# Kernel optimization log

Hardware: AMD Instinct MI355X
Metric: run time of the kernel (lower is better)

Reference implementation:

```python
"""Hybrid streaming-encoder trunk: 4 interleaved residual layers.

Layer i uses token mixer (i mod 2) alone: even layers use a multi-scale causal
pooling mixer (PoolFormer style), odd layers use chunked attention over a
9-chunk key band with a learned clipped relative-position bias and QK-norm
(streaming Conformer / U2 style). Every layer is followed by a gated MLP with a
causal depthwise convolution (width 3) between up-projection and activation.
All sub-layers are pre-RMSNorm residual branches.

Input  x: (BATCH, SEQ, D_MODEL) float32
Output y: (BATCH, SEQ, D_MODEL) float32
"""
import jax, jax.numpy as jnp
from jax import lax

D_MODEL = 1024
BATCH = 4
SEQ = 8192
DEPTH = 4

CHUNK = 64
N_MIXERS = 2
POOL_WINDOWS = (2, 4, 8, 16)
POOL_GROUPS = len(POOL_WINDOWS)
POOL_GW = D_MODEL // POOL_GROUPS
N_HEADS = 16
HEAD_DIM = D_MODEL // N_HEADS
LEFT_CHUNKS = 8
BAND_CHUNKS = LEFT_CHUNKS + 1
BAND = BAND_CHUNKS * CHUNK
REL_CLIP = 256
D_FF = 2816
CONV_W = 3
N_A = (DEPTH + 1) // 2
N_B = DEPTH // 2
EPS = 1e-6


def rmsnorm(x, g):
    xf = x.astype(jnp.float32)
    y = xf * lax.rsqrt(jnp.mean(xf * xf, axis=-1, keepdims=True) + EPS)
    return (y * g.astype(jnp.float32)).astype(x.dtype)


def pool_mixer(h, w_pool, b_pool, scale):
    """h: (B,S,D). Per group g: trailing mean over POOL_WINDOWS[g] frames minus h,
    then a per-group linear map, bias and per-channel scale."""
    B, S, D = h.shape
    hf = h.astype(jnp.float32)
    csp = jnp.concatenate([jnp.zeros((B, 1, D), jnp.float32), jnp.cumsum(hf, axis=1)], axis=1)
    t = jnp.arange(S)
    outs = []
    for g, w in enumerate(POOL_WINDOWS):
        c = csp[:, :, g * POOL_GW:(g + 1) * POOL_GW]
        upper = c[:, 1:]
        lower = jnp.concatenate([jnp.zeros((B, w - 1, POOL_GW), jnp.float32), c[:, :S - w + 1]], axis=1)
        cnt = jnp.minimum(t + 1, w).astype(jnp.float32)[None, :, None]
        outs.append((upper - lower) / cnt)
    pooled = jnp.concatenate(outs, axis=-1)
    y = (pooled - hf).astype(h.dtype).reshape(B, S, POOL_GROUPS, POOL_GW)
    y = jnp.einsum('bsgc,gcd->bsgd', y, w_pool).reshape(B, S, D) + b_pool
    return y * scale


def head_rmsnorm(x, g):
    xf = x.astype(jnp.float32)
    y = xf * lax.rsqrt(jnp.mean(xf * xf, axis=-1, keepdims=True) + EPS)
    return (y * g.astype(jnp.float32)).astype(x.dtype)


def chunk_attention(h, w_qkv, q_norm, k_norm, rel_table, w_o):
    """Each frame attends to all frames of its own chunk and the previous
    LEFT_CHUNKS chunks; computed per query chunk against the gathered key band."""
    B, S, D = h.shape
    nc = S // CHUNK
    qkv = h @ w_qkv
    q, k, v = jnp.split(qkv, 3, axis=-1)
    q = head_rmsnorm(q.reshape(B, S, N_HEADS, HEAD_DIM), q_norm)
    k = head_rmsnorm(k.reshape(B, S, N_HEADS, HEAD_DIM), k_norm)
    v = v.reshape(B, S, N_HEADS, HEAD_DIM)
    q = q.reshape(B, nc, CHUNK, N_HEADS, HEAD_DIM)
    pad = jnp.zeros((B, LEFT_CHUNKS, CHUNK, N_HEADS, HEAD_DIM), k.dtype)
    kp = jnp.concatenate([pad, k.reshape(B, nc, CHUNK, N_HEADS, HEAD_DIM)], axis=1)
    vp = jnp.concatenate([pad, v.reshape(B, nc, CHUNK, N_HEADS, HEAD_DIM)], axis=1)
    rel = jnp.arange(CHUNK)[:, None] - jnp.arange(BAND)[None, :] + LEFT_CHUNKS * CHUNK
    idx = jnp.clip(rel, -REL_CLIP, REL_CLIP) + REL_CLIP
    bias = rel_table.astype(jnp.float32)[:, idx]
    band_chunk = jnp.repeat(jnp.arange(BAND_CHUNKS), CHUNK)
    scale = HEAD_DIM ** -0.5

    def one_chunk(c):
        qc = lax.dynamic_index_in_dim(q, c, axis=1, keepdims=False)
        kb = lax.dynamic_slice_in_dim(kp, c, BAND_CHUNKS, axis=1).reshape(B, BAND, N_HEADS, HEAD_DIM)
        vb = lax.dynamic_slice_in_dim(vp, c, BAND_CHUNKS, axis=1).reshape(B, BAND, N_HEADS, HEAD_DIM)
        s = jnp.einsum('bqhd,bkhd->bhqk', qc, kb).astype(jnp.float32) * scale + bias[None]
        valid = (band_chunk + c - LEFT_CHUNKS) >= 0
        s = jnp.where(valid[None, None, None, :], s, -1e30)
        p = jax.nn.softmax(s, axis=-1).astype(vb.dtype)
        return jnp.einsum('bhqk,bkhd->bqhd', p, vb)

    o = lax.map(one_chunk, jnp.arange(nc))
    o = jnp.transpose(o, (1, 0, 2, 3, 4)).reshape(B, S, D)
    return o @ w_o


def conv_ffn(h, w_gate, w_val, conv_w, conv_b, w_out):
    """out = (silu(causal_dwconv3(h W_gate)) * (h W_val)) W_out"""
    S = h.shape[1]
    a = h @ w_gate
    ap = jnp.pad(a, ((0, 0), (CONV_W - 1, 0), (0, 0)))
    a = ap[:, 0:S] * conv_w[0] + ap[:, 1:S + 1] * conv_w[1] + ap[:, 2:S + 2] * conv_w[2] + conv_b
    return (jax.nn.silu(a) * (h @ w_val)) @ w_out


def setup_inputs(seed: int = 0) -> dict:
    key = jax.random.key(seed)
    ks = jax.random.split(key, 16)
    f32 = jnp.float32
    D, F = D_MODEL, D_FF
    nrm = lambda k, shape, s: jax.random.normal(k, shape, f32) * s
    return {
        "x": nrm(ks[0], (BATCH, SEQ, D), 1.0),
        "mix_norm": 1.0 + nrm(ks[1], (DEPTH, D), 0.02),
        "ffn_norm": 1.0 + nrm(ks[2], (DEPTH, D), 0.02),
        "pool_w": nrm(ks[3], (N_A, POOL_GROUPS, POOL_GW, POOL_GW), POOL_GW ** -0.5),
        "pool_b": nrm(ks[4], (N_A, D), 0.02),
        "pool_scale": 1.0 + nrm(ks[5], (N_A, D), 0.1),
        "attn_wqkv": nrm(ks[6], (N_B, D, 3 * D), D ** -0.5),
        "attn_q_norm": 1.0 + nrm(ks[7], (N_B, HEAD_DIM), 0.02),
        "attn_k_norm": 1.0 + nrm(ks[8], (N_B, HEAD_DIM), 0.02),
        "attn_rel_bias": nrm(ks[9], (N_B, N_HEADS, 2 * REL_CLIP + 1), 0.1),
        "attn_wo": nrm(ks[10], (N_B, D, D), D ** -0.5),
        "ffn_w_gate": nrm(ks[11], (DEPTH, D, F), D ** -0.5),
        "ffn_w_val": nrm(ks[12], (DEPTH, D, F), D ** -0.5),
        "ffn_conv_w": nrm(ks[13], (DEPTH, CONV_W, F), CONV_W ** -0.5),
        "ffn_conv_b": nrm(ks[14], (DEPTH, F), 0.02),
        "ffn_w_out": nrm(ks[15], (DEPTH, F, D), F ** -0.5),
    }


def reference(x, mix_norm, ffn_norm, pool_w, pool_b, pool_scale, attn_wqkv, attn_q_norm,
              attn_k_norm, attn_rel_bias, attn_wo, ffn_w_gate, ffn_w_val, ffn_conv_w,
              ffn_conv_b, ffn_w_out):
    for i in range(DEPTH):
        h = rmsnorm(x, mix_norm[i])
        j = i // N_MIXERS
        if i % N_MIXERS == 0:
            x = x + pool_mixer(h, pool_w[j], pool_b[j], pool_scale[j])
        else:
            x = x + chunk_attention(h, attn_wqkv[j], attn_q_norm[j], attn_k_norm[j],
                                    attn_rel_bias[j], attn_wo[j])
        h = rmsnorm(x, ffn_norm[i])
        x = x + conv_ffn(h, ffn_w_gate[i], ffn_w_val[i], ffn_conv_w[i], ffn_conv_b[i], ffn_w_out[i])
    return x
```

## Files before the change

kernel.hip:

```cpp
#include <hip/hip_runtime.h>
#include <hip/hip_cooperative_groups.h>
#include <cstdio>
#include <cstdint>
namespace cg = cooperative_groups;

#define LAS __attribute__((address_space(3)))
typedef unsigned short bf16_t;
typedef short bf16x8 __attribute__((ext_vector_type(8)));
typedef short s16x4 __attribute__((ext_vector_type(4)));
typedef float f32x4 __attribute__((ext_vector_type(4)));
typedef float f32x2 __attribute__((ext_vector_type(2)));
typedef float f32x16 __attribute__((ext_vector_type(16)));
typedef unsigned u32x4 __attribute__((ext_vector_type(4)));
typedef unsigned u32x2 __attribute__((ext_vector_type(2)));
typedef _Float16 h2 __attribute__((ext_vector_type(2)));

constexpr int D = 1024, BATCH = 4, SEQ = 8192, DEPTH = 4, M = BATCH * SEQ, FF = 2816, NH = 16;
constexpr float EPS = 1e-6f;
constexpr float LOG2E = 1.4426950408889634f;

constexpr size_t MiB = 1u << 20;
constexpr size_t WS_POOLW = 0;
constexpr size_t WS_WQK   = 1 * MiB;
constexpr size_t WS_WVT   = 9 * MiB;
// ... 292 lines not shown
#pragma unroll
        for (int n = 0; n < 2; ++n)
#pragma unroll
            for (int q = 0; q < 2; ++q) { w0h[n][q] = (h2){(_Float16)w0[n][2 * q], (_Float16)w0[n][2 * q + 1]}; w1h[n][q] = (h2){(_Float16)w1[n][2 * q], (_Float16)w1[n][2 * q + 1]};
                w2h[n][q] = (h2){(_Float16)w2[n][2 * q], (_Float16)w2[n][2 * q + 1]}; bbh[n][q] = (h2){(_Float16)bb[n][2 * q], (_Float16)bb[n][2 * q + 1]}; }
        float rr[2][4];
#pragma unroll
        for (int ai = 0; ai < 2; ++ai)
#pragma unroll
            for (int m = 0; m < 4; ++m) rr[ai][m] = rs[ui * 256 + ai * 128 + wr * 64 + m * 16 + fr];
        if (fr >= 14) {
#pragma unroll
            for (int ai = 0; ai < 2; ++ai)
#pragma unroll
                for (int n = 0; n < 2; ++n) *(LAS f32x4*)(xch + ((ai * 2 + wr) * 4 + wc) * 64 + (fr - 14) * 32 + 8 * fq + 4 * n) = acc[ai][0][3][n] * rr[ai][3];
        }
        asm volatile("s_waitcnt lgkmcnt(0)" ::: "memory"); __builtin_amdgcn_s_barrier(); asm volatile("" ::: "memory");
#pragma unroll
        for (int ai = 0; ai < 2; ++ai) {
            f32x4 pv[2];
            if (ai == 0 && wr == 0) { pv[0] = (f32x4){0.f, 0.f, 0.f, 0.f}; pv[1] = pv[0]; }
            else { const int pai = (wr == 1) ? ai : ai - 1, pwr = wr ^ 1; const int xr = (fr >= 14) ? fr - 14 : 0;
#pragma unroll
                for (int n = 0; n < 2; ++n) pv[n] = *(const LAS f32x4*)(xch + ((pai * 2 + pwr) * 4 + wc) * 64 + xr * 32 + 8 * fq + 4 * n); }
            int t1p[2][2], t2p[2][2];
#pragma unroll
            for (int n = 0; n < 2; ++n)
#pragma unroll
                for (int q = 0; q < 2; ++q) { const int pb = __builtin_bit_cast(int, __builtin_amdgcn_cvt_pkrtz(pv[n][2 * q], pv[n][2 * q + 1]));
                    t1p[n][q] = __builtin_amdgcn_mov_dpp(pb, 0x121, 0xf, 0xf, true); t2p[n][q] = __builtin_amdgcn_mov_dpp(pb, 0x122, 0xf, 0xf, true); }
#pragma unroll
            for (int m = 0; m < 4; ++m) {
                const int rl = ai * 128 + wr * 64 + m * 16 + fr;
                f32x4 a[2], o[2];
#pragma unroll
                for (int n = 0; n < 2; ++n) {
                    a[n] = acc[ai][0][m][n] * rr[ai][m];
                    const f32x4 v = acc[ai][1][m][n] * rr[ai][m];
#pragma unroll
                    for (int q = 0; q < 2; ++q) {
                        const int xb = __builtin_bit_cast(int, __builtin_amdgcn_cvt_pkrtz(a[n][2 * q], a[n][2 * q + 1]));
                        const int t1 = __builtin_amdgcn_mov_dpp(xb, 0x121, 0xf, 0xf, true), t2 = __builtin_amdgcn_mov_dpp(xb, 0x122, 0xf, 0xf, true);
                        const h2 p1 = __builtin_bit_cast(h2, (fr == 0) ? t1p[n][q] : t1), p2 = __builtin_bit_cast(h2, (fr < 2) ? t2p[n][q] : t2), x2 = __builtin_bit_cast(h2, xb);
                        t1p[n][q] = t1; t2p[n][q] = t2;
                        const h2 c = p2 * w0h[n][q] + (p1 * w1h[n][q] + (x2 * w2h[n][q] + bbh[n][q]));
                        const h2 ea = c * (h2){(_Float16)(-LOG2E), (_Float16)(-LOG2E)};
                        h2 ex; ex.x = __builtin_exp2f16(ea.x); ex.y = __builtin_exp2f16(ea.y);
                        const h2 dn = ex + (h2){(_Float16)1.f, (_Float16)1.f};
                        h2 rc; rc.x = __builtin_amdgcn_rcph(dn.x); rc.y = __builtin_amdgcn_rcph(dn.y);
                        const h2 sg = c * rc;
                        o[n][2 * q] = (float)sg.x * v[2 * q]; o[n][2 * q + 1] = (float)sg.y * v[2 * q + 1];
                    }
                }
                u32x4 pk; pk.x = cvt_pk_bf16(o[0][0], o[0][1]); pk.y = cvt_pk_bf16(o[0][2], o[0][3]); pk.z = cvt_pk_bf16(o[1][0], o[1][1]); pk.w = cvt_pk_bf16(o[1][2], o[1][3]);
                *(u32x4*)(U + (size_t)(u.pm * 256 + rl) * FF + fcol) = pk;
                if (ai == 0 && m == 0 && wr == 0 && fr < 2) {
#pragma unroll
                    for (int n = 0; n < 2; ++n) { *(f32x4*)(topa + (size_t)(u.pm * 2 + fr) * FF + fcol + 4 * n) = a[n]; *(f32x4*)(topv + (size_t)(u.pm * 2 + fr) * FF + fcol + 4 * n) = acc[0][1][0][n] * rr[0][0]; }
                }
                if (ai == 1 && m == 3 && wr == 1 && fr >= 14) {
#pragma unroll
                    for (int n = 0; n < 2; ++n) *(f32x4*)(bot + (size_t)(u.pm * 2 + fr - 14) * FF + fcol + 4 * n) = a[n];
                }
            }
        }
    }
};
template <class Sched> __device__ __forceinline__ void conv_fixup(const Sched& S, bf16_t* U, const float* bot, const float* topa, const float* topv, const float* cw, const float* cb) {
    pg8::Unit u; int tid = threadIdx.x; asm volatile("" : "+v"(tid));
    constexpr int NIT = (FF + 511) / 512;
    for (int i = 0; S.next(i, u); ++i) {
        if ((u.pm & 31) == 0) continue;
        float v[NIT][10];
#pragma unroll
        for (int k = 0; k < NIT; ++k) {
            const int f = min(tid + 512 * k, FF - 1);
            v[k][0] = bot[(size_t)((u.pm - 1) * 2) * FF + f]; v[k][1] = bot[(size_t)((u.pm - 1) * 2 + 1) * FF + f];
            v[k][2] = topa[(size_t)(u.pm * 2) * FF + f]; v[k][3] = topa[(size_t)(u.pm * 2 + 1) * FF + f];
            v[k][4] = topv[(size_t)(u.pm * 2) * FF + f]; v[k][5] = topv[(size_t)(u.pm * 2 + 1) * FF + f];
            v[k][6] = cw[f]; v[k][7] = cw[FF + f]; v[k][8] = cw[2 * FF + f]; v[k][9] = cb[f];
        }
#pragma unroll
        for (int k = 0; k < NIT; ++k) {
            const int f = tid + 512 * k;
            const float c0 = v[k][0] * v[k][6] + v[k][1] * v[k][7] + v[k][2] * v[k][8] + v[k][9], c1 = v[k][1] * v[k][6] + v[k][2] * v[k][7] + v[k][3] * v[k][8] + v[k][9];
            const unsigned r0 = cvt_pk_bf16(silu_f(c0) * v[k][4], 0.f), r1 = cvt_pk_bf16(silu_f(c1) * v[k][5], 0.f);
            if (f < FF) { U[(size_t)(u.pm * 256) * FF + f] = (bf16_t)(r0 & 0xffffu); U[(size_t)(u.pm * 256 + 1) * FF + f] = (bf16_t)(r1 & 0xffffu); }
        }
    }
    asm volatile("s_waitcnt vmcnt(0)" ::: "memory");
    __syncthreads();
}

template <int MAXU, class Sched> __device__ __forceinline__ void fill_rstd(LAS float* rs, const float* ssqp, const Sched& S, bool by_pn) {
    pg8::Unit u0; int tid = threadIdx.x; asm volatile("" : "+v"(tid));
    if (S.next(0, u0)) {
        f32x4 a[MAXU], b[MAXU]; bool have[MAXU];
#pragma unroll
        for (int i = 0; i < MAXU; ++i) {
            pg8::Unit u; have[i] = S.next(i, u); if (!have[i]) u = u0;
            const int row = 256 * (by_pn ? u.pn : u.pm) + (tid >> 1);
            const f32x4* p = (const f32x4*)(ssqp + (size_t)row * 16 + (tid & 1) * 8);
            a[i] = p[0]; b[i] = p[1];
        }
#pragma unroll
        for (int i = 0; i < MAXU; ++i) {
            float s = (a[i][0] + a[i][1]) + (a[i][2] + a[i][3]) + (b[i][0] + b[i][1]) + (b[i][2] + b[i][3]);
            s += __shfl_xor(s, 1);
            if (have[i] && !(tid & 1)) rs[i * 256 + (tid >> 1)] = rsqrtf(s * (1.f / D) + EPS);
        }
    }
    __syncthreads();
}

__device__ __forceinline__ void transpose_item(const float* W, int ldn, int k0, int n0, const float* gk, bf16_t* WT, int ldk, int drow0, LAS float* scr, int lane, const float* gn = nullptr) {
    const float gnv = gn ? gn[lane & 31] : 1.f;
    float wv[32];
#pragma unroll
    for (int i = 0; i < 32; ++i) wv[i] = W[(size_t)(k0 + 2 * i + (lane >> 5)) * ldn + n0 + (lane & 31)];
#pragma unroll
    for (int i = 0; i < 32; ++i) { const int kk = 2 * i + (lane >> 5); float v = wv[i] * gnv; if (gk) v *= gk[k0 + kk]; scr[kk * 33 + (lane & 31)] = v; }
    asm volatile("s_waitcnt lgkmcnt(0)" ::: "memory");
    const int c = lane & 7;
#pragma unroll
    for (int j = 0; j < 4; ++j) { const int n = (lane >> 3) + 8 * j; const LAS float* s = scr + (8 * c) * 33 + n;
        u32x4 o; o.x = cvt_pk_bf16(s[0 * 33], s[1 * 33]); o.y = cvt_pk_bf16(s[2 * 33], s[3 * 33]); o.z = cvt_pk_bf16(s[4 * 33], s[5 * 33]); o.w = cvt_pk_bf16(s[6 * 33], s[7 * 33]);
        *(u32x4*)(WT + (size_t)(drow0 + n) * ldk + k0 + 8 * c) = o; }
    asm volatile("s_waitcnt lgkmcnt(0)" ::: "memory");
}

struct Params {
    const float* x; const float* mix_norm; const float* ffn_norm; const float* pool_w; const float* pool_b; const float* pool_scale;
    const float* wqkv; const float* q_norm; const float* k_norm; const float* rel_bias; const float* wo;
    const float* w_gate; const float* w_val; const float* conv_w; const float* conv_b; const float* w_out;
    float* out; unsigned char* ws;
};

__device__ __forceinline__ void convert_weights(const Params& p, LAS unsigned char* lds, int gw, int NGW, int wave, int lane) {
    LAS float* scr = (LAS float*)(lds + wave * 16384);
    constexpr int I_POOL = 2 * 4 * (4 * 8);
    constexpr int I_QKV = 2 * (16 * 96);
    constexpr int I_WO = 2 * (16 * 32);
    constexpr int I_UP = 4 * 2 * (16 * 88);
    constexpr int I_OUT = 4 * (44 * 32);
    constexpr int NITEMS = I_POOL + I_QKV + I_WO + I_UP + I_OUT;
    for (int it = gw; it < NITEMS; it += NGW) {
        int r = it;
        if (r < I_POOL) {
            const int jg = r / 32, q = r % 32, kb = q / 8, nb = q % 8;
            transpose_item(p.pool_w + (size_t)jg * 65536, 256, 64 * kb, 32 * nb, nullptr, (bf16_t*)(p.ws + WS_POOLW) + (size_t)(jg >> 2) * 1024 * 256, 256, (jg & 3) * 256 + 32 * nb, scr, lane, p.pool_scale + (size_t)(jg >> 2) * D + (jg & 3) * 256 + 32 * nb);
            continue; }
        r -= I_POOL;
        if (r < I_QKV) {
            const int j = r / 1536, q = r % 1536, kb = q / 96, nb = q % 96, n0 = 32 * nb;
            const float* W = p.wqkv + (size_t)j * D * 3 * D; const float* gk = p.mix_norm + (size_t)(2 * j + 1) * D;
            if (n0 < 2048) { const int pn = n0 >> 8, nl = n0 & 255, wc = nl >> 6, dd = nl & 63, bj = dd >> 5;
                transpose_item(W, 3 * D, 64 * kb, n0, gk, (bf16_t*)(p.ws + WS_WQK) + (size_t)j * 2048 * D, D, 256 * pn + 128 * bj + 32 * wc, scr, lane); }
            else transpose_item(W, 3 * D, 64 * kb, n0, gk, (bf16_t*)(p.ws + WS_WVT) + (size_t)j * D * D, D, n0 - 2048, scr, lane);
            continue; }
        r -= I_QKV;
        if (r < I_WO) {
            const int j = r / 512, q = r % 512, kb = q / 32, nb = q % 32;
            transpose_item(p.wo + (size_t)j * D * D, D, 64 * kb, 32 * nb, nullptr, (bf16_t*)(p.ws + WS_WO) + (size_t)j * D * D, D, 32 * nb, scr, lane);
            continue; }
        r -= I_WO;
        if (r < I_UP) {
            const int i = r / 2816, q = r % 2816, isval = q / 1408, q2 = q % 1408, kb = q2 / 88, nb = q2 % 88, f0 = 32 * nb;
            const float* W = (isval ? p.w_val : p.w_gate) + (size_t)i * D * FF;
            transpose_item(W, FF, 64 * kb, f0, p.ffn_norm + (size_t)i * D, (bf16_t*)(p.ws + WS_WUP) + (size_t)i * 5632 * D, D, 256 * (f0 >> 7) + 128 * isval + (f0 & 127), scr, lane);
            continue; }
        r -= I_UP;
        {
            const int i = r / 1408, q = r % 1408, kb = q / 32, nb = q % 32;
            transpose_item(p.w_out + (size_t)i * FF * D, D, 64 * kb, 32 * nb, nullptr, (bf16_t*)(p.ws + WS_WOUT) + (size_t)i * D * FF, FF, 32 * nb, scr, lane);
        }
    }
}

template <bool IN_BF16> __device__ __forceinline__ void pool_prep(const void* xin_, const float* g, bf16_t* Y, LAS unsigned char* lds, int vcu, int G) {
    const float* xin = (const float*)xin_; const bf16_t* xinb = (const bf16_t*)xin_;
    LAS float* hs = (LAS float*)lds;
    int tid = threadIdx.x; asm volatile("" : "+v"(tid));
    const int lane = tid & 63, wave = tid >> 6;
    constexpr int RUN = 128;
    for (int run = vcu; run < M / RUN; run += G) {
        for (int k = 0; k < RUN / 16; ++k) {
            const int T0 = run * RUN + k * 16, ts0 = T0 & (SEQ - 1);
            const int nrow = (k == 0) ? 31 : 16, rbase = (k == 0) ? T0 - 15 : T0;
            {
                f32x4 v[4][4];
#pragma unroll
                for (int q = 0; q < 4; ++q) {
                    const int i = wave + 8 * q; const bool ok = (i < nrow) && (((rbase + i) & (SEQ - 1)) <= ts0 + 15) ;
                    const size_t rowo = (size_t)((i < nrow && rbase + i >= 0 && !(ts0 == 0 && k == 0 && i < 15)) ? rbase + i : T0) * D;
                    if (q < 2 || k == 0) {
                        if (IN_BF16) { const u32x2* xr = (const u32x2*)(xinb + rowo) + lane;
#pragma unroll
                            for (int j = 0; j < 4; ++j) { const u32x2 wv = xr[64 * j]; v[q][j] = (f32x4){bf_lo(wv.x), bf_hi(wv.x), bf_lo(wv.y), bf_hi(wv.y)}; } }
                        else { const f32x4* xr = (const f32x4*)(xin + rowo) + lane;
#pragma unroll
                            for (int j = 0; j < 4; ++j) v[q][j] = xr[64 * j]; }
                    }
                    (void)ok;
                }
#pragma unroll
                for (int q = 0; q < 4; ++q) {
                    const int i = wave + 8 * q;
                    if (i < nrow && (q < 2 || k == 0)) {
                        const int row = rbase + i;
                        LAS f32x4* hrow = (LAS f32x4*)(hs + (row & 31) * 1024) + lane;
                        float s = 0.f;
#pragma unroll
                        for (int j = 0; j < 4; ++j) s += (v[q][j][0] * v[q][j][0] + v[q][j][1] * v[q][j][1]) + (v[q][j][2] * v[q][j][2] + v[q][j][3] * v[q][j][3]);
                        float rstd = rsqrtf(wave_sum(s) * (1.f / D) + EPS);
                        if (ts0 == 0 && k == 0 && i < 15) rstd = 0.f;
#pragma unroll
                        for (int j = 0; j < 4; ++j) { const f32x4 gg = *((const f32x4*)g + lane + 64 * j); hrow[64 * j] = v[q][j] * rstd * gg; }
                    }
                }
            }
            __syncthreads();
            {
                const int c = 2 * tid, grp = c >> 8, w = 2 << grp;
                const LAS f32x2* hc = (const LAS f32x2*)(hs + c);
                f32x2 s = (f32x2){0.f, 0.f};
                for (int kk = 1; kk < w; ++kk) s += hc[((T0 - kk) & 31) * 512];
#pragma unroll 4
                for (int r = 0; r < 16; ++r) {
                    const f32x2 hv = hc[((T0 + r) & 31) * 512];
                    s += hv;
                    const int cnt = min(ts0 + r + 1, w);
                    const float ic = 1.f / (float)cnt;
                    const f32x2 y = s * ic - hv;
                    *(unsigned*)(Y + (size_t)(T0 + r) * D + c) = cvt_pk_bf16(y[0], y[1]);
                    s -= hc[((T0 + r - (w - 1)) & 31) * 512];
                }
            }
            __syncthreads();
        }
    }
}

__device__ __forceinline__ void conv_phase(const bf16_t* Ab, bf16_t* UV, const float* cw, const float* cb, int gthread, int nthreads) {
    constexpr int VC = FF / 8, NRUN = (M / 16) * VC;
    for (int run = gthread; run < NRUN; run += nthreads) {
        const int rb = run / VC, vc = run % VC, R0 = rb * 16, f0 = vc * 8;
        float w0[8], w1[8], w2[8], bb[8];
#pragma unroll
        for (int h = 0; h < 2; ++h) {
            const f32x4 a = *(const f32x4*)(cw + f0 + 4 * h), b = *(const f32x4*)(cw + FF + f0 + 4 * h), c = *(const f32x4*)(cw + 2 * FF + f0 + 4 * h), d = *(const f32x4*)(cb + f0 + 4 * h);
#pragma unroll
            for (int e = 0; e < 4; ++e) { w0[4 * h + e] = a[e]; w1[4 * h + e] = b[e]; w2[4 * h + e] = c[e]; bb[4 * h + e] = d[e]; }
        }
        float am2[8], am1[8];
        if ((R0 & (SEQ - 1)) == 0) {
#pragma unroll
            for (int e = 0; e < 8; ++e) { am2[e] = 0.f; am1[e] = 0.f; }
        } else {
            const u32x4 p2 = *(const u32x4*)(Ab + (size_t)(R0 - 2) * FF + f0), p1 = *(const u32x4*)(Ab + (size_t)(R0 - 1) * FF + f0);
#pragma unroll
            for (int e = 0; e < 4; ++e) { am2[2 * e] = bf_lo(p2[e]); am2[2 * e + 1] = bf_hi(p2[e]); am1[2 * e] = bf_lo(p1[e]); am1[2 * e + 1] = bf_hi(p1[e]); }
        }
#pragma unroll 4
        for (int r = 0; r < 16; ++r) {
            const size_t off = (size_t)(R0 + r) * FF + f0;
            const u32x4 pa = *(const u32x4*)(Ab + off), pv = *(const u32x4*)(UV + off);
            float a0[8], vv[8], o[8];
#pragma unroll
            for (int e = 0; e < 4; ++e) { a0[2 * e] = bf_lo(pa[e]); a0[2 * e + 1] = bf_hi(pa[e]); vv[2 * e] = bf_lo(pv[e]); vv[2 * e + 1] = bf_hi(pv[e]); }
#pragma unroll
            for (int e = 0; e < 8; ++e) {
                const float c = am2[e] * w0[e] + am1[e] * w1[e] + a0[e] * w2[e] + bb[e];
                const float sg = __builtin_amdgcn_rcpf(1.f + __builtin_amdgcn_exp2f(-c * LOG2E));
                o[e] = c * sg * vv[e];
                am2[e] = am1[e]; am1[e] = a0[e];
            }
            u32x4 pk; pk.x = cvt_pk_bf16(o[0], o[1]); pk.y = cvt_pk_bf16(o[2], o[3]); pk.z = cvt_pk_bf16(o[4], o[5]); pk.w = cvt_pk_bf16(o[6], o[7]);
            *(u32x4*)(UV + off) = pk;
        }
    }
}

__device__ __forceinline__ int crow(int r, int hi) { return (r & 3) + 8 * (r >> 2) + 4 * hi; }
constexpr int KS_PITCH = 144, VS_PITCH = 144, KS_TILE = 64 * KS_PITCH, VS_TILE = 64 * VS_PITCH;
constexpr int ATT_KS = 0, ATT_VS = 4 * KS_TILE, ATT_TB = ATT_VS + 4 * VS_TILE, TB_COPY = 656, ATT_RED = ATT_TB + 2 * 4 * TB_COPY * 4;
static_assert(ATT_RED + 128 <= RING_BYTES && ATT_TB % 16 == 0, "attention LDS map");

__device__ __forceinline__ void attn_phase(LAS unsigned char* lds, const bf16_t* Q, const bf16_t* Kb, const bf16_t* Vt, bf16_t* O, const float* relb, const float* qn, const float* kn, int vcu, int G) {
    int tid = threadIdx.x; asm volatile("" : "+v"(tid));
    const int lane = tid & 63, r32 = lane & 31, hi = lane >> 5, w = __builtin_amdgcn_readfirstlane(tid >> 6), cw = w >> 1, half = w >> 2;
    int cached0 = -1, cached1 = -1;
    float mqk; { float a = fabsf(qn[lane]), b = fabsf(kn[lane]);
#pragma unroll
        for (int o = 1; o < 64; o <<= 1) { a = fmaxf(a, __shfl_xor(a, o)); b = fmaxf(b, __shfl_xor(b, o)); }
        mqk = a * b; }
    const int iq = 32 * (w & 1) + r32;
    const int cpy = (4 - (iq & 3)) & 3;
    const int tb_lane = cpy * (TB_COPY * 4) + (4 * hi + 64 - iq - cpy) * 4;
    const int lr = tid >> 3, pc = tid & 7;
#define ATT_BAR() do { asm volatile("s_waitcnt lgkmcnt(0)" ::: "memory"); __builtin_amdgcn_s_barrier(); asm volatile("" ::: "memory"); } while (0)
#define ATT_LD(j, KR, VR) do { KR = *(const u32x4*)(Kb + (kg0 + (long)(j) * 64 * D)); VR = *(const u32x4*)(Vt + (vg0 + (long)(j) * 64)); } while (0)
#define ATT_ST(j, KR, VR) do { LAS unsigned char* kd_ = lds + ATT_KS + ((j) & 3) * KS_TILE + lr * KS_PITCH + pc * 16; LAS unsigned char* vd_ = lds + ATT_VS + ((j) & 3) * VS_TILE + lr * VS_PITCH + (pc >> 1) * 32 + (pc & 1) * 8;     \
        *(LAS u32x4*)kd_ = KR; *(LAS u32x2*)vd_ = (u32x2){VR.x, VR.y}; *(LAS u32x2*)(vd_ + 16) = (u32x2){VR.z, VR.w}; } while (0)
#define ATT_QK(j, bc, P0, P1) do { const LAS unsigned char* ks_ = lds + ATT_KS + ((j) & 3) * KS_TILE + r32 * KS_PITCH + hi * 16; \
        if ((bc) <= 3) { const float cb_ = tbl[0]; _Pragma("unroll") for (int r = 0; r < 16; ++r) { P0[r] = cb_; P1[r] = cb_; } }     \
        else { const LAS unsigned char* tp_ = (const LAS unsigned char*)tbl + (tb_lane + 256 * (bc)); \
            _Pragma("unroll") for (int g_ = 0; g_ < 4; ++g_) { const f32x4 t0_ = *(const LAS f32x4*)(tp_ + 32 * g_), t1_ = *(const LAS f32x4*)(tp_ + 32 * g_ + 128); \
                _Pragma("unroll") for (int e = 0; e < 4; ++e) { P0[4 * g_ + e] = t0_[e]; P1[4 * g_ + e] = t1_[e]; } } } \
        _Pragma("unroll") for (int d0 = 0; d0 < 4; ++d0) { \
            const bf16x8 a0_ = *(const LAS bf16x8*)(ks_ + d0 * 32), a1_ = *(const LAS bf16x8*)(ks_ + 32 * KS_PITCH + d0 * 32); \
            P0 = __builtin_amdgcn_mfma_f32_32x32x16_bf16(a0_, qr[d0], P0, 0, 0, 0); P1 = __builtin_amdgcn_mfma_f32_32x32x16_bf16(a1_, qr[d0], P1, 0, 0, 0); } } while (0)
#define ATT_SM(P0, P1, PW) do { \
        float ls0_ = 0.f, ls1_ = 0.f; \
        _Pragma("unroll") for (int r = 0; r < 16; ++r) { P0[r] = __builtin_amdgcn_exp2f(P0[r]); P1[r] = __builtin_amdgcn_exp2f(P1[r]); ls0_ += P0[r]; ls1_ += P1[r]; } \
        lrun += ls0_ + ls1_; \
        _Pragma("unroll") for (int s2 = 0; s2 < 2; ++s2) { \
            u32x4 t_; t_.x = cvt_pk_bf16(P0[8 * s2 + 0], P0[8 * s2 + 1]); t_.y = cvt_pk_bf16(P0[8 * s2 + 2], P0[8 * s2 + 3]); t_.z = cvt_pk_bf16(P0[8 * s2 + 4], P0[8 * s2 + 5]); t_.w = cvt_pk_bf16(P0[8 * s2 + 6], P0[8 * s2 + 7]); \
            PW[s2] = __builtin_bit_cast(bf16x8, t_); \
            u32x4 t2_; t2_.x = cvt_pk_bf16(P1[8 * s2 + 0], P1[8 * s2 + 1]); t2_.y = cvt_pk_bf16(P1[8 * s2 + 2], P1[8 * s2 + 3]); t2_.z = cvt_pk_bf16(P1[8 * s2 + 4], P1[8 * s2 + 5]); t2_.w = cvt_pk_bf16(P1[8 * s2 + 6], P1[8 * s2 + 7]); \
            PW[2 + s2] = __builtin_bit_cast(bf16x8, t2_); } } while (0)
#define ATT_PV(j, PW) do { const LAS unsigned char* vs_ = lds + ATT_VS + ((j) & 3) * VS_TILE + r32 * VS_PITCH + hi * 16; \
        _Pragma("unroll") for (int s2 = 0; s2 < 4; ++s2) { \
            const bf16x8 va0_ = *(const LAS bf16x8*)(vs_ + s2 * 32), va1_ = *(const LAS bf16x8*)(vs_ + 32 * VS_PITCH + s2 * 32); \
            o0 = __builtin_amdgcn_mfma_f32_32x32x16_bf16(va0_, PW[s2], o0, 0, 0, 0); o1 = __builtin_amdgcn_mfma_f32_32x32x16_bf16(va1_, PW[s2], o1, 0, 0, 0); } } while (0)
    constexpr int NUNITS = BATCH * NH * (SEQ / 256);
    u32x4 ka = {}, va = {}, kb2 = {}, vb2 = {}, kreg = {}, vreg = {}; bf16x8 qnx[4] = {};
#define ATT_UADDR(Un) const int bh_ = (Un) >> 5, qb_ = (Un) & 31, b_ = bh_ >> 4, h_ = bh_ & 15, jl_ = (qb_ < 2) ? 8 - 4 * qb_ : 0; const long rb_ = (long)b_ * SEQ; \
        const long kq_ = (rb_ + (long)(4 * qb_ - 8) * 64 + lr) * D + h_ * 64 + pc * 8, vq_ = (long)(h_ * 64 + lr) * M + rb_ + (long)(4 * qb_ - 8) * 64 + pc * 8
#define ATT_NEXT(Un, which) do { ATT_UADDR(Un); \
        if ((which) == 0) { ka = *(const u32x4*)(Kb + (kq_ + (long)jl_ * 64 * D)); va = *(const u32x4*)(Vt + (vq_ + (long)jl_ * 64)); } \
        else if ((which) == 1) { kb2 = *(const u32x4*)(Kb + (kq_ + (long)(jl_ + 1) * 64 * D)); vb2 = *(const u32x4*)(Vt + (vq_ + (long)(jl_ + 1) * 64)); } \
        else { kreg = *(const u32x4*)(Kb + (kq_ + (long)(jl_ + 2) * 64 * D)); vreg = *(const u32x4*)(Vt + (vq_ + (long)(jl_ + 2) * 64)); \
            const bf16_t* qp_ = Q + ((size_t)rb_ + (size_t)qb_ * 256 + w * 32 + r32) * D + h_ * 64 + hi * 8; \
            _Pragma("unroll") for (int d0 = 0; d0 < 4; ++d0) qnx[d0] = *(const bf16x8*)(qp_ + d0 * 16); } } while (0)
    if (vcu < NUNITS) { ATT_NEXT(vcu, 0); ATT_NEXT(vcu, 1); ATT_NEXT(vcu, 2); }
    for (int U = vcu; U < NUNITS; U += G) {
        const int bh = U >> 5, qb = U & 31, b = bh >> 4, h = bh & 15;
        const size_t rowbase = (size_t)b * SEQ;
        bf16x8 qr[4];
#pragma unroll
        for (int d0 = 0; d0 < 4; ++d0) qr[d0] = qnx[d0];
        const int slot = h >> 3;
        LAS float* tbl = (LAS float*)(lds + ATT_TB) + slot * (4 * TB_COPY); LAS float* red = (LAS float*)(lds + ATT_RED) + slot * 8;
        __syncthreads();
        if ((slot ? cached1 : cached0) != h) {
            float mb = fabsf(relb[h * 513 + tid]); if (tid == 0) mb = fmaxf(mb, fabsf(relb[h * 513 + 512]));
#pragma unroll
            for (int o = 1; o < 64; o <<= 1) mb = fmaxf(mb, __shfl_xor(mb, o));
            if (lane == 0) red[w] = mb;
            __syncthreads();
            mb = red[0];
#pragma unroll
            for (int i = 1; i < 8; ++i) mb = fmaxf(mb, red[i]);
            const float negB = -(1.02f * 8.f * LOG2E * mqk + LOG2E * mb + 0.1f);
            for (int i = tid; i < 4 * TB_COPY; i += 512) { const int c = i / TB_COPY, z = i % TB_COPY + c; tbl[i] = relb[h * 513 + (z < 320 ? 512 : (z <= 832 ? 832 - z : 0))] * LOG2E + negB; }
            if (slot) cached1 = h; else cached0 = h;
        }
        const int jlo = (qb < 2) ? 8 - 4 * qb : 0;
        const long kg0 = ((long)rowbase + (long)(4 * qb - 8) * 64 + lr) * D + h * 64 + pc * 8;
        const long vg0 = (long)(h * 64 + lr) * M + (long)rowbase + (long)(4 * qb - 8) * 64 + pc * 8;
        ATT_ST(jlo, ka, va); ATT_ST(jlo + 1, kb2, vb2);
        __syncthreads();
        float lrun = 0.f; f32x16 o0 = {}, o1 = {}, sc0 = {}, sc1 = {}; bf16x8 pw[4] = {};
        if (half == 1) ATT_BAR();
        for (int g = jlo; g <= 12; ++g) {
            const int bcg = g - cw, bcp = bcg - 1;
            const bool actg = (g <= 11) && bcg >= 0 && bcg <= 8, actp = (g - 1 >= jlo) && bcp >= 0 && bcp <= 8;
            __builtin_amdgcn_s_setprio(1);
            if (actg) ATT_QK(g, bcg, sc0, sc1);
            if (actp) ATT_PV(g - 1, pw);
            __builtin_amdgcn_s_setprio(0);
            ATT_BAR();
            if (g + 2 <= 11) ATT_ST(g + 2, kreg, vreg);
            if (g + 3 <= 11) ATT_LD(g + 3, kreg, vreg);
            if (g >= 10 && U + G < NUNITS) { if (g == 10) { ATT_NEXT(U + G, 0); ATT_NEXT(U + G, 2); } else if (g == 11) ATT_NEXT(U + G, 1); }
            if (actg) ATT_SM(sc0, sc1, pw);
            ATT_BAR();
        }
        if (half == 0) ATT_BAR();
        const float lt = lrun + __shfl_xor(lrun, 32), il = 1.f / lt;
        bf16_t* op = O + (rowbase + (size_t)qb * 256 + w * 32 + r32) * D + h * 64 + 4 * hi;
#pragma unroll
        for (int gq = 0; gq < 4; ++gq) {
            u32x2 a; a.x = cvt_pk_bf16(o0[4 * gq] * il, o0[4 * gq + 1] * il); a.y = cvt_pk_bf16(o0[4 * gq + 2] * il, o0[4 * gq + 3] * il);
            u32x2 c; c.x = cvt_pk_bf16(o1[4 * gq] * il, o1[4 * gq + 1] * il); c.y = cvt_pk_bf16(o1[4 * gq + 2] * il, o1[4 * gq + 3] * il);
            *(u32x2*)(op + 8 * gq) = a; *(u32x2*)(op + 32 + 8 * gq) = c;
        }
    }
#undef ATT_NEXT
#undef ATT_UADDR
#undef ATT_BAR
#undef ATT_LD
#undef ATT_ST
#undef ATT_QK
#undef ATT_SM
#undef ATT_PV
    __syncthreads();
}

#define XB_TMO      128
#define XB_XCNT(j)  (256  + 64 * (j))
#define XB_XSUB(j)  (1280 + 64 * (j))
#define XB_XGEN(j)  (2304 + 64 * (j))
#define XB_TOP      3328
#define XB_TOPGEN   3392
#define XCD_BAR_WORDS 3456
#define XB_SPIN_CAP (1u << 18)

__device__ __forceinline__ unsigned xb_ld(unsigned* p)              { return __hip_atomic_load(p, __ATOMIC_RELAXED, __HIP_MEMORY_SCOPE_AGENT); }
__device__ __forceinline__ unsigned xb_add(unsigned* p, unsigned v) { return __hip_atomic_fetch_add(p, v, __ATOMIC_RELAXED, __HIP_MEMORY_SCOPE_AGENT); }
__device__ __forceinline__ unsigned xb_xcc_id() { return (unsigned)__builtin_amdgcn_s_getreg((3 << 11) | 20) & 0xFu; }
#define XB_SPIN(cond, bar) do { unsigned _sp = 0; while (cond) { __builtin_amdgcn_s_sleep(1); \
    if ((++_sp & 255u) == 0u) { if (xb_ld(&(bar)[XB_TMO])) break; if (_sp > XB_SPIN_CAP) { atomicAdd(&(bar)[XB_TMO], 1u); break; } } } } while (0)

struct XcdBarrier {
    unsigned* bar; unsigned x;
    volatile LAS unsigned* st;
};

__device__ __forceinline__ XcdBarrier xcd_barrier_post(unsigned* bar, volatile LAS unsigned* st) {
    XcdBarrier b; b.bar = bar; b.x = xb_xcc_id(); b.st = st;
    if (threadIdx.x == 0) (void)xb_add(&bar[XB_XCNT(b.x)], 1u);
    return b;
}
__device__ __forceinline__ void xcd_barrier_complete(unsigned* bar, unsigned x, unsigned& nloc, unsigned& nx) {
    const unsigned G = gridDim.x * gridDim.y * gridDim.z;
    unsigned sum, cnt, mine, sp = 0u;
    for (;;) {
        sum = 0u; cnt = 0u; mine = 0u;
#pragma unroll
        for (unsigned j = 0; j < 16; ++j) { const unsigned c = xb_ld(&bar[XB_XCNT(j)]); sum += c; cnt += (c > 0u) ? 1u : 0u; mine = (j == x) ? c : mine; }
        if (sum == G) break;
        __builtin_amdgcn_s_sleep(1);
        if ((++sp & 255u) == 0u) { if (xb_ld(&bar[XB_TMO])) break; if (sp > XB_SPIN_CAP) { atomicAdd(&bar[XB_TMO], 1u); break; } }
    }
    nloc = mine > 0u ? mine : 1u; nx = cnt > 0u ? cnt : 1u;
}

__device__ __forceinline__ void xcd_barrier(const XcdBarrier& b) {
    asm volatile("s_waitcnt vmcnt(0)" ::: "memory");
    __syncthreads();
    if (threadIdx.x == 0) {
        unsigned* bar = b.bar;
        __builtin_amdgcn_s_waitcnt(0);
        unsigned nloc = b.st[0], nx = b.st[1];
        if (nloc == 0u) { xcd_barrier_complete(bar, b.x, nloc, nx); b.st[0] = nloc; b.st[1] = nx; }
        const unsigned old = xb_add(&bar[XB_XSUB(b.x)], 1u);
        const unsigned gen = old / nloc;
        if (old + 1u == (gen + 1u) * nloc) {
            __builtin_amdgcn_fence(__ATOMIC_RELEASE, "agent");
            asm volatile("s_waitcnt vmcnt(0)" ::: "memory");
            const unsigned og = xb_add(&bar[XB_TOP], 1u);
            const unsigned tg = og / nx;
            if (og + 1u == (tg + 1u) * nx) xb_add(&bar[XB_TOPGEN], 1u);
            else XB_SPIN(xb_ld(&bar[XB_TOPGEN]) == tg, bar);
            __builtin_amdgcn_fence(__ATOMIC_ACQUIRE, "agent");
            xb_add(&bar[XB_XGEN(b.x)], 1u);
            asm volatile("s_waitcnt vmcnt(0)" ::: "memory");
        } else {
            XB_SPIN(xb_ld(&bar[XB_XGEN(b.x)]) == gen, bar);
            __builtin_amdgcn_fence(__ATOMIC_ACQUIRE, "agent");
            asm volatile("s_waitcnt vmcnt(0)" ::: "memory");
        }
    }
    __syncthreads();
}

__global__ void __launch_bounds__(512, 2) fwd_megakernel(Params p) {
    extern __shared__ __attribute__((aligned(16))) unsigned char lds_raw[];
    LAS unsigned char* lds = (LAS unsigned char*)lds_raw;
    LAS float* rs = (LAS float*)(lds + RS_OFF);
    cg::grid_group grid = cg::this_grid();
    { volatile LAS unsigned* misc = (volatile LAS unsigned*)(lds + MISC_OFF); if (threadIdx.x < 2) misc[threadIdx.x] = 0u; }
    __syncthreads();
    const XcdBarrier bar = xcd_barrier_post((unsigned*)(p.ws + WS_CTL), (volatile LAS unsigned*)(lds + MISC_OFF));
    int tid = threadIdx.x; asm volatile("" : "+v"(tid));
    const int lane = tid & 63, wave = __builtin_amdgcn_readfirstlane(tid >> 6);
    const int G = gridDim.x, bx = blockIdx.x;
    const int vcu = (G % 8 == 0) ? (bx % 8) * (G / 8) + bx / 8 : bx;
    unsigned char* ws = p.ws;
    bf16_t* XB = (bf16_t*)(ws + WS_XB); float* SSQ = (float*)(ws + WS_SSQ);

    convert_weights(p, lds, vcu * 8 + wave, G * 8, wave, lane);
    __syncthreads();
    pool_prep<false>(p.x, p.mix_norm, (bf16_t*)(ws + WS_Y), lds, vcu, G);
    if (gridDim.y == 0x7fffffffu) grid.sync();
    xcd_barrier(bar);

    for (int layer = 0; layer < DEPTH; ++layer) {
        const int j = layer >> 1;
        for (int sub = 0; sub < 2; ++sub) {
            pg8::Gemm g; int N_ = D; bool affine = false; const float* ebias = nullptr; const float* escale = nullptr;
            if (sub == 0) {
                if ((layer & 1) == 0) {
                    if (layer > 0) { pool_prep<true>(XB, p.mix_norm + (size_t)layer * D, (bf16_t*)(ws + WS_Y), lds, vcu, G); xcd_barrier(bar); }
                    g = pg8::Gemm{(const bf16_t*)(ws + WS_Y), (const bf16_t*)(ws + WS_POOLW) + (size_t)j * 1024 * 256, 256, D, 256, 256};
                    ebias = p.pool_b + (size_t)j * D; escale = p.pool_scale + (size_t)j * D; affine = true;
                } else {
                    {
                        pg8::StaticOrder S; S.init(M, 2048, G, bx);
                        fill_rstd<4>(rs, SSQ, S, false);
                        pg8::Gemm gq{XB, (const bf16_t*)(ws + WS_WQK) + (size_t)j * 2048 * D, D, D, D, 0};
                        EpiQK Eq{(bf16_t*)(ws + WS_Q), (bf16_t*)(ws + WS_K), p.q_norm + j * 64, p.k_norm + j * 64, rs};
                        pg8::gemm_phase<EpiQK, pg8::StaticOrder>(lds, gq, S, Eq);
                    }
                    {
                        pg8::StaticOrder S; S.init(D, M, G, bx);
                        fill_rstd<2>(rs, SSQ, S, true);
                        pg8::Gemm gv{(const bf16_t*)(ws + WS_WVT) + (size_t)j * D * D, XB, D, D, D, 0};
                        EpiVt Ev{(bf16_t*)(ws + WS_VT), rs};
                        pg8::gemm_phase<EpiVt, pg8::StaticOrder>(lds, gv, S, Ev);
                    }
                    xcd_barrier(bar);
                    attn_phase(lds, (const bf16_t*)(ws + WS_Q), (const bf16_t*)(ws + WS_K), (const bf16_t*)(ws + WS_VT), (bf16_t*)(ws + WS_O), p.rel_bias + (size_t)j * NH * 513, p.q_norm + j * 64, p.k_norm + j * 64, vcu, G);
                    xcd_barrier(bar);
                    g = pg8::Gemm{(const bf16_t*)(ws + WS_O), (const bf16_t*)(ws + WS_WO) + (size_t)j * D * D, D, D, D, 0};
                }
            } else {
                {
                    pg8::StaticOrder S; S.init(M, 2 * FF, G, bx);
                    fill_rstd<11>(rs, SSQ, S, false);
                    pg8::Gemm gu{XB, (const bf16_t*)(ws + WS_WUP) + (size_t)layer * 5632 * D, D, D, D, 0};
                    EpiUpConv Eu{(bf16_t*)(ws + WS_UBUF), rs, (LAS float*)(lds + XCH_OFF), p.conv_w + (size_t)layer * 3 * FF, p.conv_b + (size_t)layer * FF, (float*)(ws + WS_BOT), (float*)(ws + WS_TOPA), (float*)(ws + WS_TOPV)};
                    pg8::gemm_phase<EpiUpConv, pg8::StaticOrder>(lds, gu, S, Eu);
                }
                xcd_barrier(bar);
                {   pg8::StaticOrder S; S.init(M, D, G, bx);
                    conv_fixup(S, (bf16_t*)(ws + WS_UBUF), (const float*)(ws + WS_BOT), (const float*)(ws + WS_TOPA), (const float*)(ws + WS_TOPV), p.conv_w + (size_t)layer * 3 * FF, p.conv_b + (size_t)layer * FF); }
                g = pg8::Gemm{(const bf16_t*)(ws + WS_UBUF), (const bf16_t*)(ws + WS_WOUT) + (size_t)layer * D * FF, FF, FF, FF, 0};
            }
            {
                pg8::StaticOrder S; S.init(M, N_, G, bx);
                if (affine && layer == 0) { EpiRes<true, true, false> Ea{p.x, nullptr, XB, SSQ, ebias, escale}; pg8::gemm_phase<EpiRes<true, true, false>, pg8::StaticOrder>(lds, g, S, Ea); }
                else if (affine) { EpiRes<true, false, false> Ea{nullptr, nullptr, XB, SSQ, ebias, escale}; pg8::gemm_phase<EpiRes<true, false, false>, pg8::StaticOrder>(lds, g, S, Ea); }
                else if (layer == DEPTH - 1 && sub == 1) { EpiRes<false, false, true> Ea{nullptr, p.out, XB, SSQ, nullptr, nullptr}; pg8::gemm_phase<EpiRes<false, false, true>, pg8::StaticOrder>(lds, g, S, Ea); }
                else { EpiRes<false, false, false> Ea{nullptr, nullptr, XB, SSQ, nullptr, nullptr}; pg8::gemm_phase<EpiRes<false, false, false>, pg8::StaticOrder>(lds, g, S, Ea); }
            }
            if (!(layer == DEPTH - 1 && sub == 1)) xcd_barrier(bar);
        }
    }
}

extern "C" void kernel_launch(void* const* d_in, const int* in_sizes, int n_in, void* d_out, int out_size, void* d_ws, size_t ws_size, hipStream_t stream) {
    static int grid = 0;
    if (grid == 0) {
        if (n_in != 16 || in_sizes[0] != M * D || out_size != M * D || ws_size < WS_END) { fprintf(stderr, "kernel_launch: unexpected shapes / workspace (n_in %d, ws %zu, need %zu)\n", n_in, ws_size, (size_t)WS_END); grid = -1; return; }
        int dev = 0, cus = 0, per_cu = 0;
        hipGetDevice(&dev);
        hipDeviceGetAttribute(&cus, hipDeviceAttributeMultiprocessorCount, dev);
        if (hipFuncSetAttribute((const void*)fwd_megakernel, hipFuncAttributeMaxDynamicSharedMemorySize, LDS_BYTES) != hipSuccess) { fprintf(stderr, "kernel_launch: hipFuncSetAttribute failed\n"); grid = -1; return; }
        if (hipOccupancyMaxActiveBlocksPerMultiprocessor(&per_cu, (const void*)fwd_megakernel, 512, LDS_BYTES) != hipSuccess || per_cu < 1) { fprintf(stderr, "kernel_launch: occupancy query failed (%d)\n", per_cu); per_cu = 1; }
        (void)hipGetLastError();
        grid = cus * per_cu;
        if (grid > 256) grid = 256;
        fprintf(stderr, "kernel_launch: grid %d (cus %d x %d)\n", grid, cus, per_cu);
    }
    if (grid < 0) return;
    Params p{};
    p.x = (const float*)d_in[0]; p.mix_norm = (const float*)d_in[1]; p.ffn_norm = (const float*)d_in[2]; p.pool_w = (const float*)d_in[3]; p.pool_b = (const float*)d_in[4];
    p.pool_scale = (const float*)d_in[5]; p.wqkv = (const float*)d_in[6]; p.q_norm = (const float*)d_in[7]; p.k_norm = (const float*)d_in[8]; p.rel_bias = (const float*)d_in[9];
    p.wo = (const float*)d_in[10]; p.w_gate = (const float*)d_in[11]; p.w_val = (const float*)d_in[12]; p.conv_w = (const float*)d_in[13]; p.conv_b = (const float*)d_in[14]; p.w_out = (const float*)d_in[15];
    p.out = (float*)d_out; p.ws = (unsigned char*)d_ws;
    if (hipMemsetAsync((char*)d_ws + WS_CTL, 0, CTL_BYTES, stream) != hipSuccess) { fprintf(stderr, "kernel_launch: hipMemsetAsync failed\n"); return; }
    void* args[] = {&p};
    hipError_t e = hipLaunchCooperativeKernel((const void*)fwd_megakernel, dim3(grid), dim3(512), args, LDS_BYTES, stream);
    if (e != hipSuccess) fprintf(stderr, "kernel_launch: cooperative launch failed: %s (grid %d)\n", hipGetErrorString(e), grid);
}
```

Baseline: 3.254 ms.

## Prefetch K fragments and bias init one step ahead; drop cross-unit prefetch

The QK step is split into a fragment-load part (K tiles from LDS into registers plus bias-table init of the score accumulators) and a pure MFMA part. The load part for step g+1 now runs at the end of step g, after softmax, so the MFMAs start without waiting on LDS reads. At the same time the prefetch of the next work unit's first K/V tiles and Q rows, which used to run during the last iterations of the current unit, is removed: those loads are now issued at the start of each unit. This exposes global load latency per unit in exchange for fewer live registers.

New measurement: 3.244 ms. Within noise of the previous version (-0.3%).

```diff
diff --git a/kernel.hip b/kernel.hip
--- a/kernel.hip
+++ b/kernel.hip
@@ -618,14 +618,14 @@
 #define ATT_LD(j, KR, VR) do { KR = *(const u32x4*)(Kb + (kg0 + (long)(j) * 64 * D)); VR = *(const u32x4*)(Vt + (vg0 + (long)(j) * 64)); } while (0)
 #define ATT_ST(j, KR, VR) do { LAS unsigned char* kd_ = lds + ATT_KS + ((j) & 3) * KS_TILE + lr * KS_PITCH + pc * 16; LAS unsigned char* vd_ = lds + ATT_VS + ((j) & 3) * VS_TILE + lr * VS_PITCH + (pc >> 1) * 32 + (pc & 1) * 8;     \
         *(LAS u32x4*)kd_ = KR; *(LAS u32x2*)vd_ = (u32x2){VR.x, VR.y}; *(LAS u32x2*)(vd_ + 16) = (u32x2){VR.z, VR.w}; } while (0)
-#define ATT_QK(j, bc, P0, P1) do { const LAS unsigned char* ks_ = lds + ATT_KS + ((j) & 3) * KS_TILE + r32 * KS_PITCH + hi * 16; \
+#define ATT_KPRE(j, bc, P0, P1) do { const LAS unsigned char* ks_ = lds + ATT_KS + ((j) & 3) * KS_TILE + r32 * KS_PITCH + hi * 16; \
+        _Pragma("unroll") for (int d0 = 0; d0 < 4; ++d0) { kf[2 * d0] = *(const LAS bf16x8*)(ks_ + d0 * 32); kf[2 * d0 + 1] = *(const LAS bf16x8*)(ks_ + 32 * KS_PITCH + d0 * 32); } \
         if ((bc) <= 3) { const float cb_ = tbl[0]; _Pragma("unroll") for (int r = 0; r < 16; ++r) { P0[r] = cb_; P1[r] = cb_; } }     \
         else { const LAS unsigned char* tp_ = (const LAS unsigned char*)tbl + (tb_lane + 256 * (bc)); \
             _Pragma("unroll") for (int g_ = 0; g_ < 4; ++g_) { const f32x4 t0_ = *(const LAS f32x4*)(tp_ + 32 * g_), t1_ = *(const LAS f32x4*)(tp_ + 32 * g_ + 128); \
-                _Pragma("unroll") for (int e = 0; e < 4; ++e) { P0[4 * g_ + e] = t0_[e]; P1[4 * g_ + e] = t1_[e]; } } } \
-        _Pragma("unroll") for (int d0 = 0; d0 < 4; ++d0) { \
-            const bf16x8 a0_ = *(const LAS bf16x8*)(ks_ + d0 * 32), a1_ = *(const LAS bf16x8*)(ks_ + 32 * KS_PITCH + d0 * 32); \
-            P0 = __builtin_amdgcn_mfma_f32_32x32x16_bf16(a0_, qr[d0], P0, 0, 0, 0); P1 = __builtin_amdgcn_mfma_f32_32x32x16_bf16(a1_, qr[d0], P1, 0, 0, 0); } } while (0)
+                _Pragma("unroll") for (int e = 0; e < 4; ++e) { P0[4 * g_ + e] = t0_[e]; P1[4 * g_ + e] = t1_[e]; } } } } while (0)
+#define ATT_QK(P0, P1) do { _Pragma("unroll") for (int d0 = 0; d0 < 4; ++d0) { \
+            P0 = __builtin_amdgcn_mfma_f32_32x32x16_bf16(kf[2 * d0], qr[d0], P0, 0, 0, 0); P1 = __builtin_amdgcn_mfma_f32_32x32x16_bf16(kf[2 * d0 + 1], qr[d0], P1, 0, 0, 0); } } while (0)
 #define ATT_SM(P0, P1, PW) do { \
         float ls0_ = 0.f, ls1_ = 0.f; \
         _Pragma("unroll") for (int r = 0; r < 16; ++r) { P0[r] = __builtin_amdgcn_exp2f(P0[r]); P1[r] = __builtin_amdgcn_exp2f(P1[r]); ls0_ += P0[r]; ls1_ += P1[r]; } \
@@ -639,23 +639,9 @@
         _Pragma("unroll") for (int s2 = 0; s2 < 4; ++s2) { \
             const bf16x8 va0_ = *(const LAS bf16x8*)(vs_ + s2 * 32), va1_ = *(const LAS bf16x8*)(vs_ + 32 * VS_PITCH + s2 * 32); \
             o0 = __builtin_amdgcn_mfma_f32_32x32x16_bf16(va0_, PW[s2], o0, 0, 0, 0); o1 = __builtin_amdgcn_mfma_f32_32x32x16_bf16(va1_, PW[s2], o1, 0, 0, 0); } } while (0)
-    constexpr int NUNITS = BATCH * NH * (SEQ / 256);
-    u32x4 ka = {}, va = {}, kb2 = {}, vb2 = {}, kreg = {}, vreg = {}; bf16x8 qnx[4] = {};
-#define ATT_UADDR(Un) const int bh_ = (Un) >> 5, qb_ = (Un) & 31, b_ = bh_ >> 4, h_ = bh_ & 15, jl_ = (qb_ < 2) ? 8 - 4 * qb_ : 0; const long rb_ = (long)b_ * SEQ; \
-        const long kq_ = (rb_ + (long)(4 * qb_ - 8) * 64 + lr) * D + h_ * 64 + pc * 8, vq_ = (long)(h_ * 64 + lr) * M + rb_ + (long)(4 * qb_ - 8) * 64 + pc * 8
-#define ATT_NEXT(Un, which) do { ATT_UADDR(Un); \
-        if ((which) == 0) { ka = *(const u32x4*)(Kb + (kq_ + (long)jl_ * 64 * D)); va = *(const u32x4*)(Vt + (vq_ + (long)jl_ * 64)); } \
-        else if ((which) == 1) { kb2 = *(const u32x4*)(Kb + (kq_ + (long)(jl_ + 1) * 64 * D)); vb2 = *(const u32x4*)(Vt + (vq_ + (long)(jl_ + 1) * 64)); } \
-        else { kreg = *(const u32x4*)(Kb + (kq_ + (long)(jl_ + 2) * 64 * D)); vreg = *(const u32x4*)(Vt + (vq_ + (long)(jl_ + 2) * 64)); \
-            const bf16_t* qp_ = Q + ((size_t)rb_ + (size_t)qb_ * 256 + w * 32 + r32) * D + h_ * 64 + hi * 8; \
-            _Pragma("unroll") for (int d0 = 0; d0 < 4; ++d0) qnx[d0] = *(const bf16x8*)(qp_ + d0 * 16); } } while (0)
-    if (vcu < NUNITS) { ATT_NEXT(vcu, 0); ATT_NEXT(vcu, 1); ATT_NEXT(vcu, 2); }
-    for (int U = vcu; U < NUNITS; U += G) {
+    for (int U = vcu; U < BATCH * NH * (SEQ / 256); U += G) {
         const int bh = U >> 5, qb = U & 31, b = bh >> 4, h = bh & 15;
         const size_t rowbase = (size_t)b * SEQ;
-        bf16x8 qr[4];
-#pragma unroll
-        for (int d0 = 0; d0 < 4; ++d0) qr[d0] = qnx[d0];
         const int slot = h >> 3;
         LAS float* tbl = (LAS float*)(lds + ATT_TB) + slot * (4 * TB_COPY); LAS float* red = (LAS float*)(lds + ATT_RED) + slot * 8;
         __syncthreads();
@@ -675,22 +661,29 @@
         const int jlo = (qb < 2) ? 8 - 4 * qb : 0;
         const long kg0 = ((long)rowbase + (long)(4 * qb - 8) * 64 + lr) * D + h * 64 + pc * 8;
         const long vg0 = (long)(h * 64 + lr) * M + (long)rowbase + (long)(4 * qb - 8) * 64 + pc * 8;
-        ATT_ST(jlo, ka, va); ATT_ST(jlo + 1, kb2, vb2);
+        u32x4 kreg, vreg;
+        { u32x4 ka, va, kb2, vb2; ATT_LD(jlo, ka, va); ATT_LD(jlo + 1, kb2, vb2); ATT_LD(jlo + 2, kreg, vreg);
+          ATT_ST(jlo, ka, va); ATT_ST(jlo + 1, kb2, vb2); }
+        bf16x8 qr[4];
+        { const bf16_t* qp = Q + (rowbase + (size_t)qb * 256 + w * 32 + r32) * D + h * 64 + hi * 8;
+#pragma unroll
+          for (int d0 = 0; d0 < 4; ++d0) qr[d0] = *(const bf16x8*)(qp + d0 * 16); }
         __syncthreads();
-        float lrun = 0.f; f32x16 o0 = {}, o1 = {}, sc0 = {}, sc1 = {}; bf16x8 pw[4] = {};
+        float lrun = 0.f; f32x16 o0 = {}, o1 = {}, sc0 = {}, sc1 = {}; bf16x8 pw[4] = {}, kf[8] = {};
+        { const int bc0 = jlo - cw; if (bc0 >= 0 && bc0 <= 8) ATT_KPRE(jlo, bc0, sc0, sc1); }
         if (half == 1) ATT_BAR();
         for (int g = jlo; g <= 12; ++g) {
             const int bcg = g - cw, bcp = bcg - 1;
             const bool actg = (g <= 11) && bcg >= 0 && bcg <= 8, actp = (g - 1 >= jlo) && bcp >= 0 && bcp <= 8;
             __builtin_amdgcn_s_setprio(1);
-            if (actg) ATT_QK(g, bcg, sc0, sc1);
+            if (actg) ATT_QK(sc0, sc1);
             if (actp) ATT_PV(g - 1, pw);
             __builtin_amdgcn_s_setprio(0);
             ATT_BAR();
             if (g + 2 <= 11) ATT_ST(g + 2, kreg, vreg);
             if (g + 3 <= 11) ATT_LD(g + 3, kreg, vreg);
-            if (g >= 10 && U + G < NUNITS) { if (g == 10) { ATT_NEXT(U + G, 0); ATT_NEXT(U + G, 2); } else if (g == 11) ATT_NEXT(U + G, 1); }
             if (actg) ATT_SM(sc0, sc1, pw);
+            if (g + 1 <= 11 && bcg + 1 >= 0 && bcg + 1 <= 8) ATT_KPRE(g + 1, bcg + 1, sc0, sc1);
             ATT_BAR();
         }
         if (half == 0) ATT_BAR();
@@ -703,12 +696,11 @@
             *(u32x2*)(op + 8 * gq) = a; *(u32x2*)(op + 32 + 8 * gq) = c;
         }
     }
-#undef ATT_NEXT
-#undef ATT_UADDR
 #undef ATT_BAR
 #undef ATT_LD
 #undef ATT_ST
 #undef ATT_QK
+#undef ATT_KPRE
 #undef ATT_SM
 #undef ATT_PV
     __syncthreads();
```
